# Performance work log

Measured on AMD Instinct MI355X. Metric: run time of the kernel, lower is better.

Reference implementation:

```python
"""Hybrid decoder layer: macaron SwiGLU pair around parallel head groups
(forgetting attention + gated linear attention) with sandwich RMSNorm and
gated per-layer input embeddings.

Inputs:  x (BATCH, SEQ, D_MODEL) float32, p (DEPTH, BATCH, SEQ, 256) float32,
         per-layer weights stacked on a leading DEPTH axis.
Output:  (BATCH, SEQ, D_MODEL).
"""
import jax, jax.numpy as jnp
from jax import lax
import numpy as np

D_MODEL = 4096
BATCH = 1
SEQ = 8192
DEPTH = 1

PLE_DIM = 256
D_FF = 11008
EPS = 1e-6
MACARON_WEIGHT = 0.5
FOX_HEAD_DIM = 128
FOX_WIDTH = D_MODEL // 2
FOX_HEADS = FOX_WIDTH // FOX_HEAD_DIM
Q_BLOCK = 128
GLA_WIDTH = D_MODEL - FOX_WIDTH
GLA_HEADS = 4
GLA_HEAD_V = GLA_WIDTH // GLA_HEADS
GLA_KEY_WIDTH = GLA_WIDTH // 2
GLA_HEAD_K = GLA_KEY_WIDTH // GLA_HEADS
GLA_GATE_RANK = 16
GLA_TAU = 16.0
GLA_CHUNK = 64
IN_SPLIT_SIZES = (FOX_WIDTH, FOX_WIDTH, FOX_WIDTH, FOX_HEADS,
                  GLA_KEY_WIDTH, GLA_KEY_WIDTH, GLA_WIDTH, GLA_WIDTH, GLA_GATE_RANK)
W_IN_COLS = 3 * FOX_WIDTH + FOX_HEADS + 2 * GLA_KEY_WIDTH + 2 * GLA_WIDTH + GLA_GATE_RANK


def rms_norm(x, g):
    xf = x.astype(jnp.float32)
    y = xf * lax.rsqrt(jnp.mean(xf * xf, axis=-1, keepdims=True) + EPS)
    return (y * g.astype(jnp.float32)).astype(x.dtype)


def swiglu(x, w_gate, w_up, w_down):
    return (jax.nn.silu(x @ w_gate) * (x @ w_up)) @ w_down


def forgetting_attention(q, k, v, log_f):
    """Causal softmax attention with logit bias sum_{s<j<=t} log f_j.
    q,k,v: (B,S,H,dh); log_f: (B,S,H) float32. Returns (B,S,H,dh)."""
    B, S, H, dh = q.shape
    n_blk = S // Q_BLOCK
    scale = dh ** -0.5
    qf = jnp.transpose(q, (0, 2, 1, 3)).astype(jnp.float32) * scale
    kf = jnp.transpose(k, (0, 2, 1, 3)).astype(jnp.float32)
    vf = jnp.transpose(v, (0, 2, 1, 3)).astype(jnp.float32)
    c = jnp.transpose(jnp.cumsum(log_f, axis=1), (0, 2, 1))
    k_pos = jnp.arange(S)

    def block(i):
        start = i * Q_BLOCK
        qb = lax.dynamic_slice_in_dim(qf, start, Q_BLOCK, axis=2)
        cb = lax.dynamic_slice_in_dim(c, start, Q_BLOCK, axis=2)
        s = jnp.einsum('bhqd,bhkd->bhqk', qb, kf) + cb[..., :, None] - c[:, :, None, :]
        q_pos = start + jnp.arange(Q_BLOCK)
        s = jnp.where(k_pos[None, :] <= q_pos[:, None], s, -jnp.inf)
        pr = jax.nn.softmax(s, axis=-1)
        return jnp.einsum('bhqk,bhkd->bhqd', pr, vf)

    o = lax.map(block, jnp.arange(n_blk))
    o = jnp.transpose(o, (1, 0, 3, 2, 4)).reshape(B, S, H, dh)
    return o.astype(q.dtype)


def gla_chunked(q, k, v, log_a):
    """Gated linear attention S_t = diag(a_t) S_{t-1} + k_t^T v_t, o_t = q_t S_t,
    evaluated chunk-wise. q,k,log_a: (B,S,H,dk); v: (B,S,H,dv). Returns float32 (B,S,H,dv)."""
    B, S, H, dk = q.shape
    dv = v.shape[-1]
    C = GLA_CHUNK
    n = S // C

    def chunks(t):
        return jnp.transpose(t.astype(jnp.float32).reshape(B, n, C, H, t.shape[-1]), (0, 3, 1, 2, 4))

    qc = chunks(q) * (dk ** -0.5)
    kc = chunks(k)
    vc = chunks(v)
    b = jnp.cumsum(chunks(log_a), axis=3)
    b_last = b[:, :, :, -1:, :]
    q_dec = qc * jnp.exp(b)
    k_inv = kc * jnp.exp(-b)
    k_to_end = kc * jnp.exp(b_last - b)
    causal = jnp.tril(jnp.ones((C, C), dtype=bool))
    A = jnp.where(causal, jnp.einsum('bhnqd,bhnkd->bhnqk', q_dec, k_inv), 0.0)
    o_intra = jnp.einsum('bhnqk,bhnke->bhnqe', A, vc)

    def step(state, inp):
        qd, kd, vv, dl = inp
        o = jnp.einsum('bhcd,bhde->bhce', qd, state)
        state = jnp.exp(dl)[..., None] * state + jnp.einsum('bhcd,bhce->bhde', kd, vv)
        return state, o

    xs = (jnp.transpose(q_dec, (2, 0, 1, 3, 4)),
          jnp.transpose(k_to_end, (2, 0, 1, 3, 4)),
          jnp.transpose(vc, (2, 0, 1, 3, 4)),
          jnp.transpose(b_last[:, :, :, 0, :], (2, 0, 1, 3)))
    state0 = jnp.zeros((B, H, dk, dv), jnp.float32)
    _, o_inter = lax.scan(step, state0, xs)
    o = o_intra + jnp.transpose(o_inter, (1, 2, 0, 3, 4))
    return jnp.transpose(o, (0, 2, 3, 1, 4)).reshape(B, S, H, dv)


def _w(key, shape, fan_in):
    return jax.random.normal(key, shape, jnp.float32) * (fan_in ** -0.5)


def _g(key, shape):
    return 1.0 + 0.02 * jax.random.normal(key, shape, jnp.float32)


def setup_inputs(seed: int = 0) -> dict:
    key = jax.random.key(seed)
    ks = jax.random.split(key, 23)
    L = DEPTH
    return {
        "x": jax.random.normal(ks[0], (BATCH, SEQ, D_MODEL), jnp.float32),
        "p": jax.random.normal(ks[1], (DEPTH, BATCH, SEQ, PLE_DIM), jnp.float32),
        "ffn1_norm_pre": _g(ks[2], (L, D_MODEL)),
        "ffn1_w_gate": _w(ks[3], (L, D_MODEL, D_FF), D_MODEL),
        "ffn1_w_up": _w(ks[4], (L, D_MODEL, D_FF), D_MODEL),
        "ffn1_w_down": _w(ks[5], (L, D_FF, D_MODEL), D_FF),
        "ffn1_norm_post": _g(ks[6], (L, D_MODEL)),
        "mix_norm_pre": _g(ks[7], (L, D_MODEL)),
        "w_in": _w(ks[8], (L, D_MODEL, W_IN_COLS), D_MODEL),
        "fox_b_f": 0.1 * jax.random.normal(ks[9], (L, FOX_HEADS), jnp.float32),
        "gla_w_gate": _w(ks[10], (L, GLA_GATE_RANK, GLA_KEY_WIDTH), GLA_GATE_RANK),
        "gla_b_gate": 0.1 * jax.random.normal(ks[11], (L, GLA_KEY_WIDTH), jnp.float32),
        "gla_norm_g": _g(ks[12], (L, GLA_HEAD_V)),
        "w_o": _w(ks[13], (L, D_MODEL, D_MODEL), D_MODEL),
        "mix_norm_post": _g(ks[14], (L, D_MODEL)),
        "ffn2_norm_pre": _g(ks[15], (L, D_MODEL)),
        "ffn2_w_gate": _w(ks[16], (L, D_MODEL, D_FF), D_MODEL),
        "ffn2_w_up": _w(ks[17], (L, D_MODEL, D_FF), D_MODEL),
        "ffn2_w_down": _w(ks[18], (L, D_FF, D_MODEL), D_FF),
        "ffn2_norm_post": _g(ks[19], (L, D_MODEL)),
        "ple_w_proj": _w(ks[20], (L, PLE_DIM, D_MODEL), PLE_DIM),
        "ple_norm": _g(ks[21], (L, D_MODEL)),
        "ple_w_gate": _w(ks[22], (L, D_MODEL, D_MODEL), D_MODEL),
    }


def reference(x, p, ffn1_norm_pre, ffn1_w_gate, ffn1_w_up, ffn1_w_down, ffn1_norm_post,
              mix_norm_pre, w_in, fox_b_f, gla_w_gate, gla_b_gate, gla_norm_g, w_o, mix_norm_post,
              ffn2_norm_pre, ffn2_w_gate, ffn2_w_up, ffn2_w_down, ffn2_norm_post,
              ple_w_proj, ple_norm, ple_w_gate):
    B, S, _ = x.shape
    offsets = np.cumsum(IN_SPLIT_SIZES)[:-1].tolist()
    h = x
    for i in range(DEPTH):
        f1 = swiglu(rms_norm(h, ffn1_norm_pre[i]), ffn1_w_gate[i], ffn1_w_up[i], ffn1_w_down[i])
        h = h + MACARON_WEIGHT * rms_norm(f1, ffn1_norm_post[i])

        a = rms_norm(h, mix_norm_pre[i])
        proj = a @ w_in[i]
        fq, fk, fv, ff, gq, gk, gv, gr, glr = jnp.split(proj, offsets, axis=-1)

        log_f = jax.nn.log_sigmoid((ff + fox_b_f[i]).astype(jnp.float32))
        o_fox = forgetting_attention(fq.reshape(B, S, FOX_HEADS, FOX_HEAD_DIM),
                                     fk.reshape(B, S, FOX_HEADS, FOX_HEAD_DIM),
                                     fv.reshape(B, S, FOX_HEADS, FOX_HEAD_DIM), log_f)

        log_a = jax.nn.log_sigmoid((glr @ gla_w_gate[i] + gla_b_gate[i]).astype(jnp.float32)) / GLA_TAU
        o_gla = gla_chunked(gq.reshape(B, S, GLA_HEADS, GLA_HEAD_K),
                            gk.reshape(B, S, GLA_HEADS, GLA_HEAD_K),
                            gv.reshape(B, S, GLA_HEADS, GLA_HEAD_V),
                            log_a.reshape(B, S, GLA_HEADS, GLA_HEAD_K))
        o_gla = rms_norm(o_gla, gla_norm_g[i]).astype(h.dtype) * jax.nn.silu(gr).reshape(B, S, GLA_HEADS, GLA_HEAD_V)

        mixed = jnp.concatenate([o_fox.reshape(B, S, FOX_WIDTH).astype(h.dtype),
                                 o_gla.reshape(B, S, GLA_WIDTH)], axis=-1)
        h = h + rms_norm(mixed @ w_o[i], mix_norm_post[i])

        f2 = swiglu(rms_norm(h, ffn2_norm_pre[i]), ffn2_w_gate[i], ffn2_w_up[i], ffn2_w_down[i])
        h = h + MACARON_WEIGHT * rms_norm(f2, ffn2_norm_post[i])

        e = rms_norm(p[i] @ ple_w_proj[i], ple_norm[i])
        h = h + e * jax.nn.sigmoid(h @ ple_w_gate[i])
    return h
```

## Files before the change

kernel.hip:

```cpp
#include <hip/hip_runtime.h>
#include <cstdio>
#include <cstdint>
namespace pg8 {
#define PG8_LAS __attribute__((address_space(3)))
typedef unsigned short bf16_t;
typedef short bf16x8 __attribute__((ext_vector_type(8)));
typedef float f32x4 __attribute__((ext_vector_type(4)));
typedef unsigned u32x4 __attribute__((ext_vector_type(4)));
constexpr int BM = 256, BK = 64, HALF = 128, HTB = HALF * BK * 2  , STAGE_BYTES = 8 * HTB, NXCD = 8, WGM = 8;

__host__ __device__ __forceinline__ int lds_byte(int r, int c) { const int st = (r >> 4) * 2 + (c >> 5), rr = r & 15, cc = c & 31, ob = rr * 64 + cc * 2; return st * 1024 + (ob ^ (((ob >> 9) & 1) << 5)); }
__host__ __device__ __forceinline__ void stage_rc(int b, int& R, int& C) { const int st = b / 1024, sb = b % 1024, swz = sb ^ (((sb >> 9) & 1) << 5); R = (st >> 1) * 16 + swz / 64; C = (st & 1) * 32 + (swz % 64) / 2; }
__host__ __device__ __forceinline__ int perm32(int rho) { const int n = rho >> 4, i = rho & 15; return 8 * (i >> 2) + 4 * n + (i & 3); }

struct Unit { int pm, pn; };
struct Gemm { const bf16_t* A; const bf16_t* Bt; int M, N, K; };

struct StaticOrder {
    int nM, nN, nwg, G, c;
    __host__ __device__ void init(int M, int N, int G_, int c_) { nM = M / BM; nN = N / BM; nwg = nM * nN; G = G_; c = c_; }
    __host__ __device__ bool next(int i, Unit& u) const {
        const long L = (long)i * G + c; if (L >= nwg) return false;
        int wgid = (int)L; { const int q = nwg / NXCD, r = nwg % NXCD, xcd = wgid % NXCD, off = wgid / NXCD; wgid = (xcd < r ? xcd * (q + 1) : r * (q + 1) + (xcd - r) * q) + off; }
        const int nig = WGM * nN, gid = wgid / nig, fm = gid * WGM, gsz = (nM - fm) < WGM ? (nM - fm) : WGM;
// ... 185 lines not shown
                for (int m = 0; m < 4; ++m)
#pragma unroll
                    for (int n = 0; n < 2; ++n) acc[a][b][m][n] = (f32x4){0.f, 0.f, 0.f, 0.f};
        cur = nxt; cA = nA; cB = nB; ++ui;
        if constexpr (ALIGN_EPI) { if (wr == 1) PG8_BAR; }
    }
    PG8_WAIT_V(0);
    if constexpr (!ALIGN_EPI) { if (wr == 0) PG8_BAR; }
    PG8_BAR;
    if constexpr (Epi::AFTER_DRAIN) { E.fused(acc, cur, wr, wc, fr, fq, lds, wid, lane); S.done(cur); }
#undef PG8_SA
#undef PG8_SB
#undef PG8_STAGE
#undef PG8_LDA
#undef PG8_LDB
#undef PG8_MMA
#undef PG8_WAIT_V
#undef PG8_WAIT_L
#undef PG8_BAR
#undef PG8_SCHED
}
}

constexpr int NWAVES = 8;
#ifndef MK_N_LAUNCHES
#define MK_N_LAUNCHES 1
#endif
#ifndef SIMPLE_ATTN
#define SIMPLE_ATTN 0
#endif
#ifndef SIMPLE_GLA
#define SIMPLE_GLA 0
#endif
constexpr int N_PHASES = 14;
constexpr bool ONE_LAUNCH = (MK_N_LAUNCHES == 1);

constexpr int S = 8192, DM = 4096, DFF = 11008, PLE = 256;
constexpr int FH = 16, FD = 128, FW = 2048;
constexpr int GH = 4, GDK = 256, GDV = 512, GKW = 1024, GVW = 2048, GRANK = 16, GC = 64, NCH = S / GC;
constexpr int WIN_COLS = 12320, NWIN = 12288;
constexpr float EPS = 1e-6f;
constexpr float FOX_SCALE = 0.08838834764831845f;

constexpr size_t MiB = 1u << 20;
constexpr size_t WS_CTL = 0, CTL_ZERO_BYTES = 1 * MiB;
constexpr size_t WS_WSK = 1 * MiB;
constexpr size_t WS_WPP = 2 * MiB;
constexpr size_t WS_W1GU = 4 * MiB;
constexpr size_t WS_W1D = 176 * MiB;
constexpr size_t WS_W2GU = 262 * MiB;
constexpr size_t WS_W2D = 434 * MiB;
constexpr size_t WS_WIN = 520 * MiB;
constexpr size_t WS_WO = 616 * MiB;
constexpr size_t WS_WPG = 648 * MiB;
constexpr size_t WS_H = 680 * MiB;
constexpr size_t WS_F = 808 * MiB;
constexpr size_t WS_XN = 936 * MiB;
constexpr size_t WS_MIX = 1000 * MiB;
constexpr size_t WS_ACT = 1064 * MiB;
constexpr size_t WS_Q = 1064 * MiB, WS_K = 1096 * MiB, WS_V = 1128 * MiB;
constexpr size_t WS_GQ = 1160 * MiB, WS_GK = 1176 * MiB;
constexpr size_t WS_GV = 1192 * MiB, WS_GR = 1224 * MiB;
constexpr size_t WS_QDEC = 1256 * MiB, WS_KTE = 1272 * MiB, WS_VT = 1288 * MiB, WS_AM = 1320 * MiB;
constexpr size_t WS_MISC = 1324 * MiB;
constexpr size_t WS_OGLA = 1328 * MiB;
constexpr size_t WS_ERAW = 1256 * MiB;
constexpr size_t WS_PBF = 1392 * MiB;
constexpr size_t WS_END = 1396 * MiB;
static_assert(WS_ERAW + (size_t)S * DM * 4 <= WS_PBF && WS_ACT + (size_t)S * DFF * 2 <= WS_ERAW && WS_OGLA + (size_t)S * GVW * 4 <= WS_PBF, "d_ws map");
constexpr int CW_TMO = 0, CW_CODE = 1;
constexpr int CW_BAR = 4096;

constexpr int RING_OFF = 0, RING_BYTES = 131072;
constexpr int LDS_BYTES = 147456;
constexpr int LDSCTL_OFF = LDS_BYTES - 1024, MISC_OFF = LDSCTL_OFF + 320;

#define GAS __attribute__((address_space(1)))
#define LAS __attribute__((address_space(3)))
typedef unsigned short bf16;
typedef unsigned v4u __attribute__((ext_vector_type(4)));
typedef unsigned v2u __attribute__((ext_vector_type(2)));
typedef float f32x4 __attribute__((ext_vector_type(4)));
typedef float f32x16 __attribute__((ext_vector_type(16)));
typedef short bf16x8 __attribute__((ext_vector_type(8)));
typedef GAS unsigned gu32;
typedef GAS unsigned long long gu64;
#define RLX_AGENT __ATOMIC_RELAXED, __HIP_MEMORY_SCOPE_AGENT
#define LDS_WAIT() asm volatile("s_waitcnt lgkmcnt(0)" ::: "memory")
#define VM_WAIT() asm volatile("s_waitcnt vmcnt(0)" ::: "memory")
__device__ __forceinline__ unsigned f2bf(float f) { unsigned u = __builtin_bit_cast(unsigned, f); return (u + 0x7fffu + ((u >> 16) & 1u)) >> 16; }
__device__ __forceinline__ unsigned pk2(float lo, float hi) { return f2bf(lo) | (f2bf(hi) << 16); }
__device__ __forceinline__ float bf2f(unsigned short b) { return __builtin_bit_cast(float, (unsigned)b << 16); }
__device__ __forceinline__ float bflo(unsigned w) { return __builtin_bit_cast(float, w << 16); }
__device__ __forceinline__ float bfhi(unsigned w) { return __builtin_bit_cast(float, w & 0xffff0000u); }
__device__ __forceinline__ float log_sigmoid_f(float z) { return fminf(z, 0.f) - log1pf(expf(-fabsf(z))); }
#define XB_TMO      128
#define XB_XCNT(j)  (256  + 64 * (j))
#define XB_XSUB(j)  (1280 + 64 * (j))
#define XB_XGEN(j)  (2304 + 64 * (j))
#define XB_TOP      3328
#define XB_TOPGEN   3392
#define XCD_BAR_WORDS 3456
#define XB_SPIN_CAP (1u << 21)

// ... 115 lines not shown
        s2 += (v[j].x * v[j].x + v[j].y * v[j].y) + (v[j].z * v[j].z + v[j].w * v[j].w);
        if ((j & 3) == 3) asm volatile("" ::: "memory"); }
    GAS v2u* o8 = (GAS v2u*)bout + lane;
    if (NORM2) { const float r2 = 1.f / sqrtf(wave_sum(s2) * (1.f / DM) + EPS);
#pragma unroll
        for (int j = 0; j < 16; ++j) { const f32x4 gg = g2r[64 * j]; v2u w; w.x = pk2(v[j].x * r2 * gg.x, v[j].y * r2 * gg.y); w.y = pk2(v[j].z * r2 * gg.z, v[j].w * r2 * gg.w); o8[64 * j] = w;
            if ((j & 7) == 7) asm volatile("" ::: "memory"); } }
    else {
#pragma unroll
        for (int j = 0; j < 16; ++j) { v2u w; w.x = pk2(v[j].x, v[j].y); w.y = pk2(v[j].z, v[j].w); o8[64 * j] = w; } }
}

__device__ __forceinline__ void skinny_gemm(Frame& F, const bf16* XN, const bf16* WSK, float* FFGLR) {
    LAS float* red = (LAS float*)(F.lds + RING_OFF);
    const int r = F.lane & 31, h = F.lane >> 5;
    for (int blk = F.vcu; blk < S / 32; blk += F.G) {
        const bf16* ap = XN + (size_t)(blk * 32 + r) * DM + F.wave * 512 + 8 * h; const bf16* bp = WSK + (size_t)r * DM + F.wave * 512 + 8 * h;
        f32x16 acc = {};
#pragma unroll 8
        for (int ks = 0; ks < 32; ++ks) { const bf16x8 a = *(const GAS bf16x8*)(ap + ks * 16), b = *(const GAS bf16x8*)(bp + ks * 16);
            acc = __builtin_amdgcn_mfma_f32_32x32x16_bf16(a, b, acc, 0, 0, 0); }
        __syncthreads();
#pragma unroll
        for (int i = 0; i < 16; ++i) red[(F.wave * 32 + ((i & 3) + 8 * (i >> 2) + 4 * h)) * 33 + r] = acc[i];
        __syncthreads();
        for (int e = F.tid; e < 1024; e += NWAVES * 64) { const int row = e >> 5, col = e & 31; float s = 0.f;
#pragma unroll
            for (int w = 0; w < 8; ++w) s += red[(w * 32 + row) * 33 + col];
            FFGLR[(size_t)(blk * 32 + row) * 32 + col] = s; }
    }
    __syncthreads();
}

constexpr float CF_SCALE = SIMPLE_ATTN ? 1.0f : 11.313708498984761f;
__device__ __forceinline__ void fox_prep(Frame& F, const float* FFGLR, const float* bfv, float* cf) {
    LAS float* sc = (LAS float*)(F.lds + RING_OFF);
    for (int hd = F.vcu; hd < FH; hd += F.G) {
        const float b = bfv[hd]; const int t0 = F.tid * 16; float v[16]; float run = 0.f;
#pragma unroll
        for (int j = 0; j < 16; ++j) { run += log_sigmoid_f(FFGLR[(size_t)(t0 + j) * 32 + hd] + b); v[j] = run; }
        float inc = run;
#pragma unroll
        for (int o = 1; o < 64; o <<= 1) { const float n = __shfl_up(inc, o); if (F.lane >= o) inc += n; }
        __syncthreads();
        if (F.lane == 63) sc[512 + F.wave] = inc;
        __syncthreads();
        float woff = 0.f;
        for (int w = 0; w < F.wave; ++w) woff += sc[512 + w];
        const float excl = woff + inc - run;
#pragma unroll
        for (int j = 0; j < 16; ++j) cf[(size_t)hd * S + t0 + j] = (v[j] + excl) * CF_SCALE;
    }
    __syncthreads();
}

#if SIMPLE_ATTN
__device__ __forceinline__ void attn_simple(Frame& F, const bf16* Q, const bf16* K, const bf16* V, const float* cf, bf16* MIX) {
    LAS unsigned char* kt = F.lds + RING_OFF; LAS unsigned char* vt = kt + 16384; LAS float* ck = (LAS float*)(vt + 16384);
    const int row = F.tid >> 3, part = F.tid & 7;
    for (int item = F.vcu; item < FH * (S / 64); item += F.G) {
        const int hd = item & 15, qb = (S / 64 - 1) - (item >> 4), qrow = qb * 64 + row;
        float q[16], o[16]; float m = -1e30f, l = 0.f;
        { const GAS v4u* qp = (const GAS v4u*)(Q + ((size_t)hd * S + qrow) * FD + part * 16); const v4u a = qp[0], b = qp[1];
          const unsigned w[8] = {a.x, a.y, a.z, a.w, b.x, b.y, b.z, b.w};
#pragma unroll
          for (int j = 0; j < 8; ++j) { q[2 * j] = bflo(w[j]) * FOX_SCALE; q[2 * j + 1] = bfhi(w[j]) * FOX_SCALE; } }
// ... 272 lines not shown
#pragma unroll
    for (int r = 0; r < 16; ++r) rli[r] = __builtin_amdgcn_rcpf(li_l[crow(r, hi)]);
    bf16* Ow = B.O + cur.hd * D + (size_t)(cur.P0 + wid * QBLK) * LDO;
#pragma unroll
    for (int r = 0; r < 16; ++r) { const int orow = crow(r, hi);
#pragma unroll
        for (int d0 = 0; d0 < 4; ++d0) { const float v = o[d0][r] * rli[r];
            const float vn = __shfl_xor(v, 1);
            if ((r32 & 1) == 0) *(unsigned*)(Ow + (size_t)orow * LDO + d0 * 32 + r32) = cvtpk(v, vn); } }
    SBAR();
#pragma unroll
    for (int d0 = 0; d0 < 8; ++d0) *(bf16x8*)(Qw + KSWZ(r32, ((d0 & 3) * 16 + hi * 8) * 2) + (d0 >> 2) * 128) = qt[d0];
    __syncthreads();
#undef RESC
#undef KBASE
#undef MASKT
#undef SEAM_K0
#undef HALF_STEP
}
#undef ROW
#undef VMW
#undef VMWN
#undef SLOAD_H
#undef CLOAD
#undef SWRITE_HK
#undef SWRITE_HV
#undef SWRITE_H
#undef KSWZ
#undef SBAR
}
#endif

#if !SIMPLE_ATTN
__device__ __forceinline__ fa::BlockRef fox_ref(int item, int pass) {
    const int y = item & 15, qb = pass ? 31 - y : y; fa::BlockRef r; r.hd = item >> 4; r.P0 = qb * fa::QB; r.jlo = 0;
    return r;
}
__device__ __forceinline__ void fox_phase(Frame& F, char* lds, const bf16* Q, const bf16* K, const bf16* V, const float* CS, bf16* MIX) {
    constexpr int NITEMS = FH * 16;
    int item = F.vcu; if (item >= NITEMS) return;
    int pass = 0;
    const fa::Bases B{Q, K, V, CS, MIX};
    fa::BlockRef cur = fox_ref(item, 0);
    fa::Seam Sm;
    fa::fox_prime(B, cur, lds, Sm);
    for (;;) {
        const bool more_pass = pass == 0, more_item = item + F.G < NITEMS, last = !more_pass && !more_item;
        int itn = item, passn = pass + 1;
        if (!more_pass) { passn = 0; itn = more_item ? item + F.G : item; }
        const fa::BlockRef nxt = last ? cur : fox_ref(itn, passn);
        fa::fox_block(B, cur, nxt, lds, Sm);
        if (last) break;
        cur = nxt; item = itn; pass = passn;
    }
}
#endif

#if !SIMPLE_GLA
constexpr int GP_GLR = 0, GP_TOT = 4096, GP_QD = 6144, GP_KI = GP_QD + 64 * 528, GP_KET = GP_KI + 64 * 528, GP_AS = GP_KET + 256 * 144, GP_END = GP_AS + 64 * 144;
static_assert(GP_END <= 131072, "gla prep LDS");
__device__ __forceinline__ void gla_prep(Frame& F, const bf16* GQ, const bf16* GK, const bf16* GV, const float* FFGLR, const float* Wg, const float* bg,
                                         bf16* QDF, bf16* KEF, bf16* AMF, bf16* VTF, float* DL) {
    LAS float* glr = (LAS float*)(F.lds + GP_GLR); LAS float* tot = (LAS float*)(F.lds + GP_TOT);
    LAS unsigned char* QD = F.lds + GP_QD; LAS unsigned char* KI = F.lds + GP_KI; LAS unsigned char* KET = F.lds + GP_KET; LAS unsigned char* AS = F.lds + GP_AS;
    const int tid = F.tid, lane = F.lane, r = lane & 31, hh = lane >> 5;
    for (int job = F.vcu; job < NCH * GH; job += F.G) {
        const int n = job >> 2, h = job & 3, t0 = n * GC;
        __syncthreads();
        for (int e = tid; e < 1024; e += NWAVES * 64) glr[e] = FFGLR[(size_t)(t0 + (e >> 4)) * 32 + 16 + (e & 15)];
        {
            const int c = tid, slice = c >> 5, cr = c & 31; const bf16* vp = GV + (size_t)t0 * GVW + h * GDV + c;
            bf16* vo = VTF + ((size_t)((n * 4 + h) * 16 + slice) * 4) * 512 + cr * 8;
#pragma unroll
            for (int ks = 0; ks < 4; ++ks)
#pragma unroll
                for (int half = 0; half < 2; ++half) { unsigned short e[8];
#pragma unroll
                    for (int j = 0; j < 8; ++j) e[j] = vp[(size_t)(16 * ks + 8 * half + j) * GVW];
                    v4u o; o.x = e[0] | ((unsigned)e[1] << 16); o.y = e[2] | ((unsigned)e[3] << 16); o.z = e[4] | ((unsigned)e[5] << 16); o.w = e[6] | ((unsigned)e[7] << 16);
                    *(GAS v4u*)(vo + ks * 512 + half * 256) = o; }
        }
        __syncthreads();
        const int d = tid & 255, th = tid >> 8, col = h * GDK + d;
// ... 95 lines not shown
        GLA_LOAD(A, 0);
        for (int n = 0; n < NCH; n += 2) {
            GLA_LOAD(B, n + 1);
            GLA_STEP(A, n);
            if (n + 2 < NCH) GLA_LOAD(A, n + 2);
            GLA_STEP(B, n + 1);
        }
#undef GLA_LOAD
#undef GLA_STEP
    }
    __syncthreads();
}
#endif

struct Args { const float* in[23]; float* out; unsigned char* ws; int ph_lo, ph_hi, li, pad; };
__global__ void __launch_bounds__(NWAVES * 64, 2) fwd(Args args) {
    extern __shared__ __attribute__((aligned(16))) unsigned char lds[];
    Frame F;
    F.lds = (LAS unsigned char*)lds;
    F.MISC = (volatile LAS unsigned*)(F.lds + MISC_OFF);
    F.tid = threadIdx.x; F.lane = F.tid & 63; F.wave = __builtin_amdgcn_readfirstlane(F.tid >> 6);
    F.G = gridDim.x; { const int bx = blockIdx.x; F.vcu = (F.G % 8 == 0) ? (bx % 8) * (F.G / 8) + bx / 8 : bx; }
    unsigned char* ws = args.ws;
    F.ctl = (gu32*)(ws + WS_CTL);
    for (int u = F.tid; u < (LDS_BYTES - LDSCTL_OFF) / 4; u += NWAVES * 64) ((LAS unsigned*)(F.lds + LDSCTL_OFF))[u] = 0u;
    __syncthreads();
    XcdBarrier bar; bar.bar = (unsigned*)(F.ctl + CW_BAR); bar.x = 0; bar.st = nullptr;
    if (ONE_LAUNCH) bar = xcd_barrier_post((unsigned*)(F.ctl + CW_BAR), F.MISC + 8);
#define GRID_BAR() do { if (ONE_LAUNCH) xcd_barrier(bar); } while (0)
    const int lo = args.ph_lo, hi = args.ph_hi;
#define IN(k) (lo <= (k) && (k) < hi)
#define PHASE_BEGIN() do { int t_ = threadIdx.x; asm volatile("" : "+v"(t_)); F.tid = t_; F.lane = t_ & 63; F.wave = __builtin_amdgcn_readfirstlane(t_ >> 6); } while (0)
#define BOTH(k) (IN(k) && IN((k) + 1))
#define gw (F.vcu * NWAVES + F.wave)
#define NGW (F.G * NWAVES)
    const float* x = args.in[0];
    bf16* W1GU = (bf16*)(ws + WS_W1GU); bf16* W1D = (bf16*)(ws + WS_W1D); bf16* W2GU = (bf16*)(ws + WS_W2GU); bf16* W2D = (bf16*)(ws + WS_W2D);
    bf16* WIN = (bf16*)(ws + WS_WIN); bf16* WSK = (bf16*)(ws + WS_WSK); bf16* WO = (bf16*)(ws + WS_WO); bf16* WPG = (bf16*)(ws + WS_WPG); bf16* WPP = (bf16*)(ws + WS_WPP);
    float* H = (float*)(ws + WS_H); float* Fb = (float*)(ws + WS_F); bf16* XN = (bf16*)(ws + WS_XN); bf16* MIX = (bf16*)(ws + WS_MIX); bf16* ACT = (bf16*)(ws + WS_ACT);
    bf16* Qb = (bf16*)(ws + WS_Q); bf16* Kb = (bf16*)(ws + WS_K); bf16* Vb = (bf16*)(ws + WS_V);
    bf16* GQ = (bf16*)(ws + WS_GQ); bf16* GK = (bf16*)(ws + WS_GK); bf16* GV = (bf16*)(ws + WS_GV); bf16* GR = (bf16*)(ws + WS_GR);
    float* CF = (float*)(ws + WS_MISC); float* FFGLR = (float*)(ws + WS_MISC + 1 * MiB); float* RSTDE = (float*)(ws + WS_WSK + 512 * 1024);
    float* OGLA = (float*)(ws + WS_OGLA); float* ERAW = (float*)(ws + WS_ERAW); bf16* PBF = (bf16*)(ws + WS_PBF);

    if (IN(0)) { PHASE_BEGIN();
        LAS float* scr = (LAS float*)(F.lds + RING_OFF + F.wave * 16384);
        constexpr int I_GU = (DM / 64) * (DFF / 32), I_D = (DFF / 64) * (DM / 32), I_IN = (DM / 64) * (WIN_COLS / 32), I_SQ = (DM / 64) * (DM / 32), I_PP = (PLE / 64) * (DM / 32);
        constexpr int NITEMS = 4 * I_GU + 2 * I_D + I_IN + 2 * I_SQ + I_PP;
        for (int it = gw; it < NITEMS; it += NGW) {
            int r = it;
            if (r < I_GU) { p0_transpose_item(args.in[3], DFF, DM, scr, r / (DFF / 32), r % (DFF / 32), F.lane, RmGateUp{W1GU, 0}); continue; } r -= I_GU;
            if (r < I_GU) { p0_transpose_item(args.in[4], DFF, DM, scr, r / (DFF / 32), r % (DFF / 32), F.lane, RmGateUp{W1GU, 1}); continue; } r -= I_GU;
            if (r < I_D) { p0_transpose_item(args.in[5], DM, DFF, scr, r / (DM / 32), r % (DM / 32), F.lane, RmPlain{W1D, DFF}); continue; } r -= I_D;
            if (r < I_GU) { p0_transpose_item(args.in[16], DFF, DM, scr, r / (DFF / 32), r % (DFF / 32), F.lane, RmGateUp{W2GU, 0}); continue; } r -= I_GU;
            if (r < I_GU) { p0_transpose_item(args.in[17], DFF, DM, scr, r / (DFF / 32), r % (DFF / 32), F.lane, RmGateUp{W2GU, 1}); continue; } r -= I_GU;
            if (r < I_D) { p0_transpose_item(args.in[18], DM, DFF, scr, r / (DM / 32), r % (DM / 32), F.lane, RmPlain{W2D, DFF}); continue; } r -= I_D;
            if (r < I_IN) { p0_transpose_item(args.in[8], WIN_COLS, DM, scr, r / (WIN_COLS / 32), r % (WIN_COLS / 32), F.lane, RmWin{WIN, WSK}); continue; } r -= I_IN;
            if (r < I_SQ) { p0_transpose_item(args.in[13], DM, DM, scr, r / (DM / 32), r % (DM / 32), F.lane, RmPlain{WO, DM}); continue; } r -= I_SQ;
            if (r < I_SQ) { p0_transpose_item(args.in[22], DM, DM, scr, r / (DM / 32), r % (DM / 32), F.lane, RmPlain{WPG, DM}); continue; } r -= I_SQ;
            p0_transpose_item(args.in[20], DM, PLE, scr, r / (DM / 32), r % (DM / 32), F.lane, RmPlain{WPP, PLE});
        }
        for (int m = gw; m < S; m += NGW) norm_row_to_bf16(x + (size_t)m * DM, args.in[2], XN + (size_t)m * DM, F.lane);
        { const float* p = args.in[1]; const int gt = F.vcu * NWAVES * 64 + F.tid, NT = F.G * NWAVES * 64;
          for (int i = gt; i < S * PLE / 4; i += NT) { const f32x4 v = ((const GAS f32x4*)p)[i]; v2u w; w.x = pk2(v.x, v.y); w.y = pk2(v.z, v.w); ((GAS v2u*)PBF)[i] = w; } }
        if (BOTH(0)) GRID_BAR();
    }
    if (IN(1)) { PHASE_BEGIN();
        pg8::Gemm g{XN, W1GU, S, 2 * DFF, DM}; pg8::StaticOrder So; So.init(S, 2 * DFF, F.G, (int)blockIdx.x);
        pg8::EpiSwiGLU E{ACT, DFF};
        pg8::gemm_phase<pg8::EpiSwiGLU, pg8::StaticOrder, true, true>(F.lds + RING_OFF, g, So, E);
        if (BOTH(1)) GRID_BAR();
    }
    if (IN(2)) { PHASE_BEGIN();
        pg8::Gemm g{ACT, W1D, S, DM, DFF}; pg8::StaticOrder So; So.init(S, DM, F.G, (int)blockIdx.x);
        pg8::EpiF32 E{Fb, DM};
        pg8::gemm_phase<pg8::EpiF32, pg8::StaticOrder, true, true>(F.lds + RING_OFF, g, So, E);
        if (BOTH(2)) GRID_BAR();
    }
    if (IN(3)) { PHASE_BEGIN();
        for (int m = gw; m < S; m += NGW) resid_row<true>(Fb + (size_t)m * DM, x + (size_t)m * DM, 0.5f, args.in[6], args.in[7], H + (size_t)m * DM, XN + (size_t)m * DM, F.lane);
        if (BOTH(3)) GRID_BAR();
    }
    if (IN(4)) { PHASE_BEGIN();
        pg8::Gemm g{XN, WIN, S, NWIN, DM}; pg8::StaticOrder So; So.init(S, NWIN, F.G, (int)blockIdx.x);
        pg8::EpiWin E{Qb, S};
        pg8::gemm_phase<pg8::EpiWin, pg8::StaticOrder, true, true>(F.lds + RING_OFF, g, So, E);
        skinny_gemm(F, XN, WSK, FFGLR);
        if (BOTH(4)) GRID_BAR();
    }
    if (IN(5)) { PHASE_BEGIN();
        fox_prep(F, FFGLR, args.in[9], CF);
#if !SIMPLE_GLA
        gla_prep(F, GQ, GK, GV, FFGLR, args.in[10], args.in[11], (bf16*)(ws + WS_QDEC), (bf16*)(ws + WS_KTE), (bf16*)(ws + WS_AM), (bf16*)(ws + WS_VT), (float*)(ws + WS_MISC + 2560 * 1024));
#endif
        if (BOTH(5)) GRID_BAR();
    }
    if (IN(6)) { PHASE_BEGIN();
#if SIMPLE_GLA
        gla_simple(F, GQ, GK, GV, FFGLR, args.in[10], args.in[11], OGLA);
#else
        gla_scan(F, (const bf16*)(ws + WS_QDEC), (const bf16*)(ws + WS_KTE), (const bf16*)(ws + WS_AM), (const bf16*)(ws + WS_VT), (const float*)(ws + WS_MISC + 2560 * 1024), OGLA);
#endif
#if SIMPLE_ATTN
        attn_simple(F, Qb, Kb, Vb, CF, MIX);
#else
        fox_phase(F, (char*)lds + RING_OFF, Qb, Kb, Vb, CF, MIX);
#endif
        if (BOTH(6)) GRID_BAR();
    }
    if (IN(7)) { PHASE_BEGIN();
        gla_post(F, OGLA, GR, args.in[12], MIX);
        if (BOTH(7)) GRID_BAR();
    }
    if (IN(8)) { PHASE_BEGIN();
        pg8::Gemm g{MIX, WO, S, DM, DM}; pg8::StaticOrder So; So.init(S, DM, F.G, (int)blockIdx.x);
        pg8::EpiF32 E{Fb, DM};
        pg8::gemm_phase<pg8::EpiF32, pg8::StaticOrder, true, true>(F.lds + RING_OFF, g, So, E);
        if (BOTH(8)) GRID_BAR();
    }
    if (IN(9)) { PHASE_BEGIN();
        for (int m = gw; m < S; m += NGW) resid_row<true>(Fb + (size_t)m * DM, H + (size_t)m * DM, 1.0f, args.in[14], args.in[15], H + (size_t)m * DM, XN + (size_t)m * DM, F.lane);
        if (BOTH(9)) GRID_BAR();
    }
    if (IN(10)) { PHASE_BEGIN();
        pg8::Gemm g{XN, W2GU, S, 2 * DFF, DM}; pg8::StaticOrder So; So.init(S, 2 * DFF, F.G, (int)blockIdx.x);
        pg8::EpiSwiGLU E{ACT, DFF};
        pg8::gemm_phase<pg8::EpiSwiGLU, pg8::StaticOrder, true, true>(F.lds + RING_OFF, g, So, E);
        if (BOTH(10)) GRID_BAR();
    }
    if (IN(11)) { PHASE_BEGIN();
        { pg8::Gemm g{ACT, W2D, S, DM, DFF}; pg8::StaticOrder So; So.init(S, DM, F.G, (int)blockIdx.x);
          pg8::EpiF32 E{Fb, DM};
          pg8::gemm_phase<pg8::EpiF32, pg8::StaticOrder, true, true>(F.lds + RING_OFF, g, So, E); }
        { pg8::Gemm g{PBF, WPP, S, DM, PLE}; pg8::StaticOrder So; So.init(S, DM, F.G, (int)blockIdx.x);
          pg8::EpiF32 E{ERAW, DM};
          pg8::gemm_phase<pg8::EpiF32, pg8::StaticOrder, true, true>(F.lds + RING_OFF, g, So, E); }
        if (BOTH(11)) GRID_BAR();
    }
    if (IN(12)) { PHASE_BEGIN();
        for (int m = gw; m < S; m += NGW) {
            resid_row<false>(Fb + (size_t)m * DM, H + (size_t)m * DM, 0.5f, args.in[19], args.in[19], H + (size_t)m * DM, XN + (size_t)m * DM, F.lane);
            const GAS f32x4* er = (const GAS f32x4*)(ERAW + (size_t)m * DM) + F.lane; float s = 0.f;
#pragma unroll
            for (int j = 0; j < 16; ++j) { const f32x4 v = er[64 * j]; s += (v.x * v.x + v.y * v.y) + (v.z * v.z + v.w * v.w); }
            s = wave_sum(s); if (F.lane == 0) RSTDE[m] = 1.f / sqrtf(s * (1.f / DM) + EPS);
        }
        if (BOTH(12)) GRID_BAR();
    }
    if (IN(13)) { PHASE_BEGIN();
        pg8::Gemm g{XN, WPG, S, DM, DM}; pg8::StaticOrder So; So.init(S, DM, F.G, (int)blockIdx.x);
        pg8::EpiPleGate E{H, ERAW, RSTDE, args.in[21], args.out, DM};
        pg8::gemm_phase<pg8::EpiPleGate, pg8::StaticOrder, true, true>(F.lds + RING_OFF, g, So, E);
    }
#undef IN
#undef gw
#undef NGW
#undef PHASE_BEGIN
#undef BOTH
#undef GRID_BAR
}

extern "C" void kernel_launch(void* const* d_in, const int* in_sizes, int n_in, void* d_out, int out_size, void* d_ws, size_t ws_size, hipStream_t stream) {
    static int grid = 0;
    if (grid == 0) {
        if (n_in != 23 || in_sizes[0] != S * DM || out_size != S * DM || ws_size < WS_END) {
            fprintf(stderr, "kernel_launch: built for 23 inputs, x/out of %d floats, >= %zu bytes of workspace; got n_in %d, in0 %d, out %d, ws %zu; nothing launched\n", S * DM, (size_t)WS_END, n_in, n_in > 0 ? in_sizes[0] : -1, out_size, ws_size);
            grid = -1; return; }
        int dev = 0, cus = 0, per_cu = 0;
        if (hipGetDevice(&dev) != hipSuccess || hipDeviceGetAttribute(&cus, hipDeviceAttributeMultiprocessorCount, dev) != hipSuccess) { fprintf(stderr, "kernel_launch: device query failed\n"); grid = -1; return; }
        if (hipFuncSetAttribute((const void*)fwd, hipFuncAttributeMaxDynamicSharedMemorySize, LDS_BYTES) != hipSuccess) { fprintf(stderr, "kernel_launch: hipFuncSetAttribute failed\n"); grid = -1; return; }
        if (hipOccupancyMaxActiveBlocksPerMultiprocessor(&per_cu, (const void*)fwd, NWAVES * 64, LDS_BYTES) != hipSuccess || per_cu < 1)
            fprintf(stderr, "kernel_launch: note: occupancy query reports %d workgroups per CU\n", per_cu);
        (void)hipGetLastError();
        grid = cus;
    }
    if (grid < 0) return;
    if (hipMemsetAsync((char*)d_ws + WS_CTL, 0, CTL_ZERO_BYTES, stream) != hipSuccess) { fprintf(stderr, "kernel_launch: hipMemsetAsync failed\n"); return; }
    Args a{};
    for (int i = 0; i < 23; ++i) a.in[i] = (const float*)d_in[i];
    a.out = (float*)d_out; a.ws = (unsigned char*)d_ws;
    if (ONE_LAUNCH) {
        a.ph_lo = 0; a.ph_hi = N_PHASES; a.li = 0;
        hipLaunchKernelGGL(fwd, dim3(grid), dim3(NWAVES * 64), LDS_BYTES, stream, a);
    } else {
        for (int li = 0; li < N_PHASES; ++li) { a.ph_lo = li; a.ph_hi = li + 1; a.li = li;
// ... 6 lines not shown
```

Baseline: 6.168 ms.

## Skip negligible forgetting-attention key blocks using Q/K norm bounds and probe repeats

Computes per-head maximum squared norms of Q and K with atomic max into control memory. Each query block uses these to find the earliest 64-key chunk whose cumulative forget-gate decay, minus a bound on the largest possible logit, is not below a threshold, and starts the attention loop there. Older chunks, whose softmax weights would be vanishingly small, are skipped. Also adds PROBE_REPEAT macros that repeat phases for timing experiments, off by default. The skipping is an approximation whose bound depends on the constant 30, and the new norm pass adds a full read of Q and K.

```diff
diff --git a/kernel.hip b/kernel.hip
--- a/kernel.hip
+++ b/kernel.hip
@@ -241,6 +241,9 @@
 #ifndef SIMPLE_GLA
 #define SIMPLE_GLA 0
 #endif
+#ifndef PROBE_REPEAT
+#define PROBE_REPEAT -1
+#endif
 constexpr int N_PHASES = 14;
 constexpr bool ONE_LAUNCH = (MK_N_LAUNCHES == 1);
 
@@ -279,6 +282,7 @@
 static_assert(WS_ERAW + (size_t)S * DM * 4 <= WS_PBF && WS_ACT + (size_t)S * DFF * 2 <= WS_ERAW && WS_OGLA + (size_t)S * GVW * 4 <= WS_PBF, "d_ws map");
 constexpr int CW_TMO = 0, CW_CODE = 1;
 constexpr int CW_BAR = 4096;
+constexpr int CW_NRM = 2048;
 
 constexpr int RING_OFF = 0, RING_BYTES = 131072;
 constexpr int LDS_BYTES = 147456;
@@ -460,6 +464,20 @@
     __syncthreads();
 }
 
+
+__device__ __forceinline__ void fox_norms(Frame& F, const bf16* Q, const bf16* K, gu32* NRM) {
+    const int gw_ = F.vcu * NWAVES + F.wave, ngw = F.G * NWAVES, sub = F.lane >> 4, l16 = F.lane & 15;
+    for (int hd = 0; hd < FH; ++hd) { float mq = 0.f, mk = 0.f;
+        for (int r0 = gw_ * 4; r0 < S; r0 += ngw * 4) { const size_t o = ((size_t)hd * S + r0 + sub) * FD + l16 * 8;
+            const v4u a = *(const GAS v4u*)(Q + o), b = *(const GAS v4u*)(K + o);
+            float sq = bflo(a.x) * bflo(a.x) + bfhi(a.x) * bfhi(a.x) + bflo(a.y) * bflo(a.y) + bfhi(a.y) * bfhi(a.y) + bflo(a.z) * bflo(a.z) + bfhi(a.z) * bfhi(a.z) + bflo(a.w) * bflo(a.w) + bfhi(a.w) * bfhi(a.w);
+            float sk = bflo(b.x) * bflo(b.x) + bfhi(b.x) * bfhi(b.x) + bflo(b.y) * bflo(b.y) + bfhi(b.y) * bfhi(b.y) + bflo(b.z) * bflo(b.z) + bfhi(b.z) * bfhi(b.z) + bflo(b.w) * bflo(b.w) + bfhi(b.w) * bfhi(b.w);
+#pragma unroll
+            for (int o2 = 1; o2 < 16; o2 <<= 1) { sq += __shfl_xor(sq, o2); sk += __shfl_xor(sk, o2); }
+            mq = fmaxf(mq, sq); mk = fmaxf(mk, sk); }
+        mq = fmaxf(mq, __shfl_xor(mq, 16)); mq = fmaxf(mq, __shfl_xor(mq, 32)); mk = fmaxf(mk, __shfl_xor(mk, 16)); mk = fmaxf(mk, __shfl_xor(mk, 32));
+        if (F.lane == 0) { __hip_atomic_fetch_max(NRM + 2 * hd, __builtin_bit_cast(unsigned, mq), RLX_AGENT); __hip_atomic_fetch_max(NRM + 2 * hd + 1, __builtin_bit_cast(unsigned, mk), RLX_AGENT); } }
+}
 constexpr float CF_SCALE = SIMPLE_ATTN ? 1.0f : 11.313708498984761f;
 __device__ __forceinline__ void fox_prep(Frame& F, const float* FFGLR, const float* bfv, float* cf) {
     LAS float* sc = (LAS float*)(F.lds + RING_OFF);
@@ -798,23 +816,35 @@
 #endif
 
 #if !SIMPLE_ATTN
-__device__ __forceinline__ fa::BlockRef fox_ref(int item, int pass) {
-    const int y = item & 15, qb = pass ? 31 - y : y; fa::BlockRef r; r.hd = item >> 4; r.P0 = qb * fa::QB; r.jlo = 0;
+__device__ __forceinline__ int fox_jlo(const float* CS, const gu32* NRM, int hd, int P0, int lane) {
+    const float qm2 = __builtin_bit_cast(float, __hip_atomic_load(NRM + 2 * hd, RLX_AGENT)), km2 = __builtin_bit_cast(float, __hip_atomic_load(NRM + 2 * hd + 1, RLX_AGENT));
+    const float braw = 30.0f * 11.313708498984761f + 2.0f * sqrtf(qm2 * km2) * 1.0001f + 1.0f;
+    const float* c = CS + (size_t)hd * S; const float c0 = c[P0]; const int jd = P0 >> 6;
+    const int j0 = lane, j1 = lane + 64;
+    const bool p0 = j0 <= jd && (c0 - c[64 * (j0 <= jd ? j0 : jd) + 63] > -braw), p1 = j1 <= jd && (c0 - c[64 * (j1 <= jd ? j1 : jd) + 63] > -braw);
+    const unsigned long long b0 = __ballot(p0), b1 = __ballot(p1);
+    int jl = b0 ? __builtin_ctzll(b0) : (b1 ? 64 + __builtin_ctzll(b1) : jd);
+    return __builtin_amdgcn_readfirstlane(jl < jd ? jl : jd);
+}
+__device__ __forceinline__ fa::BlockRef fox_ref(int item, int pass, int jl0, int jl1) {
+    const int y = item & 15, qb = pass ? 31 - y : y; fa::BlockRef r; r.hd = (item >> 4) & 15; r.P0 = qb * fa::QB; r.jlo = pass ? jl1 : jl0;
     return r;
 }
-__device__ __forceinline__ void fox_phase(Frame& F, char* lds, const bf16* Q, const bf16* K, const bf16* V, const float* CS, bf16* MIX) {
-    constexpr int NITEMS = FH * 16;
+__device__ __forceinline__ void fox_phase(Frame& F, char* lds, const bf16* Q, const bf16* K, const bf16* V, const float* CS, const gu32* NRM, bf16* MIX) {
+    constexpr int NITEMS = FH * 16 * (PROBE_REPEAT == 61 ? 2 : 1);
     int item = F.vcu; if (item >= NITEMS) return;
     int pass = 0;
     const fa::Bases B{Q, K, V, CS, MIX};
-    fa::BlockRef cur = fox_ref(item, 0);
+    int jl0 = fox_jlo(CS, NRM, (item >> 4) & 15, (item & 15) * fa::QB, F.lane), jl1 = fox_jlo(CS, NRM, (item >> 4) & 15, (31 - (item & 15)) * fa::QB, F.lane);
+    fa::BlockRef cur = fox_ref(item, 0, jl0, jl1);
     fa::Seam Sm;
     fa::fox_prime(B, cur, lds, Sm);
     for (;;) {
         const bool more_pass = pass == 0, more_item = item + F.G < NITEMS, last = !more_pass && !more_item;
         int itn = item, passn = pass + 1;
-        if (!more_pass) { passn = 0; itn = more_item ? item + F.G : item; }
-        const fa::BlockRef nxt = last ? cur : fox_ref(itn, passn);
+        if (!more_pass) { passn = 0; itn = more_item ? item + F.G : item;
+            if (more_item) { jl0 = fox_jlo(CS, NRM, (itn >> 4) & 15, (itn & 15) * fa::QB, F.lane); jl1 = fox_jlo(CS, NRM, (itn >> 4) & 15, (31 - (itn & 15)) * fa::QB, F.lane); } }
+        const fa::BlockRef nxt = last ? cur : fox_ref(itn, passn, jl0, jl1);
         fa::fox_block(B, cur, nxt, lds, Sm);
         if (last) break;
         cur = nxt; item = itn; pass = passn;
@@ -976,6 +1006,7 @@
 #define IN(k) (lo <= (k) && (k) < hi)
 #define PHASE_BEGIN() do { int t_ = threadIdx.x; asm volatile("" : "+v"(t_)); F.tid = t_; F.lane = t_ & 63; F.wave = __builtin_amdgcn_readfirstlane(t_ >> 6); } while (0)
 #define BOTH(k) (IN(k) && IN((k) + 1))
+#define REP(k) for (int rep_ = 0; rep_ < ((PROBE_REPEAT) == (k) ? 2 : 1); ++rep_)
 #define gw (F.vcu * NWAVES + F.wave)
 #define NGW (F.G * NWAVES)
     const float* x = args.in[0];
@@ -987,7 +1018,7 @@
     float* CF = (float*)(ws + WS_MISC); float* FFGLR = (float*)(ws + WS_MISC + 1 * MiB); float* RSTDE = (float*)(ws + WS_WSK + 512 * 1024);
     float* OGLA = (float*)(ws + WS_OGLA); float* ERAW = (float*)(ws + WS_ERAW); bf16* PBF = (bf16*)(ws + WS_PBF);
 
-    if (IN(0)) { PHASE_BEGIN();
+    if (IN(0)) { PHASE_BEGIN(); REP(0) {
         LAS float* scr = (LAS float*)(F.lds + RING_OFF + F.wave * 16384);
         constexpr int I_GU = (DM / 64) * (DFF / 32), I_D = (DFF / 64) * (DM / 32), I_IN = (DM / 64) * (WIN_COLS / 32), I_SQ = (DM / 64) * (DM / 32), I_PP = (PLE / 64) * (DM / 32);
         constexpr int NITEMS = 4 * I_GU + 2 * I_D + I_IN + 2 * I_SQ + I_PP;
@@ -1007,81 +1038,99 @@
         for (int m = gw; m < S; m += NGW) norm_row_to_bf16(x + (size_t)m * DM, args.in[2], XN + (size_t)m * DM, F.lane);
         { const float* p = args.in[1]; const int gt = F.vcu * NWAVES * 64 + F.tid, NT = F.G * NWAVES * 64;
           for (int i = gt; i < S * PLE / 4; i += NT) { const f32x4 v = ((const GAS f32x4*)p)[i]; v2u w; w.x = pk2(v.x, v.y); w.y = pk2(v.z, v.w); ((GAS v2u*)PBF)[i] = w; } }
+        }
         if (BOTH(0)) GRID_BAR();
     }
-    if (IN(1)) { PHASE_BEGIN();
+    if (IN(1)) { PHASE_BEGIN(); REP(1) {
         pg8::Gemm g{XN, W1GU, S, 2 * DFF, DM}; pg8::StaticOrder So; So.init(S, 2 * DFF, F.G, (int)blockIdx.x);
         pg8::EpiSwiGLU E{ACT, DFF};
         pg8::gemm_phase<pg8::EpiSwiGLU, pg8::StaticOrder, true, true>(F.lds + RING_OFF, g, So, E);
+        }
         if (BOTH(1)) GRID_BAR();
     }
-    if (IN(2)) { PHASE_BEGIN();
+    if (IN(2)) { PHASE_BEGIN(); REP(2) {
         pg8::Gemm g{ACT, W1D, S, DM, DFF}; pg8::StaticOrder So; So.init(S, DM, F.G, (int)blockIdx.x);
         pg8::EpiF32 E{Fb, DM};
         pg8::gemm_phase<pg8::EpiF32, pg8::StaticOrder, true, true>(F.lds + RING_OFF, g, So, E);
+        }
         if (BOTH(2)) GRID_BAR();
     }
-    if (IN(3)) { PHASE_BEGIN();
+    if (IN(3)) { PHASE_BEGIN(); REP(3) {
         for (int m = gw; m < S; m += NGW) resid_row<true>(Fb + (size_t)m * DM, x + (size_t)m * DM, 0.5f, args.in[6], args.in[7], H + (size_t)m * DM, XN + (size_t)m * DM, F.lane);
+        }
         if (BOTH(3)) GRID_BAR();
     }
-    if (IN(4)) { PHASE_BEGIN();
+    if (IN(4)) { PHASE_BEGIN(); REP(4) {
         pg8::Gemm g{XN, WIN, S, NWIN, DM}; pg8::StaticOrder So; So.init(S, NWIN, F.G, (int)blockIdx.x);
         pg8::EpiWin E{Qb, S};
         pg8::gemm_phase<pg8::EpiWin, pg8::StaticOrder, true, true>(F.lds + RING_OFF, g, So, E);
         skinny_gemm(F, XN, WSK, FFGLR);
+        }
         if (BOTH(4)) GRID_BAR();
     }
-    if (IN(5)) { PHASE_BEGIN();
+    if (IN(5)) { PHASE_BEGIN(); REP(5) {
         fox_prep(F, FFGLR, args.in[9], CF);
+#if !SIMPLE_ATTN
+        fox_norms(F, Qb, Kb, F.ctl + CW_NRM);
+#endif
 #if !SIMPLE_GLA
         gla_prep(F, GQ, GK, GV, FFGLR, args.in[10], args.in[11], (bf16*)(ws + WS_QDEC), (bf16*)(ws + WS_KTE), (bf16*)(ws + WS_AM), (bf16*)(ws + WS_VT), (float*)(ws + WS_MISC + 2560 * 1024));
 #endif
+        }
         if (BOTH(5)) GRID_BAR();
     }
-    if (IN(6)) { PHASE_BEGIN();
+    if (IN(6)) { PHASE_BEGIN(); REP(6) {
 #if SIMPLE_GLA
         gla_simple(F, GQ, GK, GV, FFGLR, args.in[10], args.in[11], OGLA);
 #else
         gla_scan(F, (const bf16*)(ws + WS_QDEC), (const bf16*)(ws + WS_KTE), (const bf16*)(ws + WS_AM), (const bf16*)(ws + WS_VT), (const float*)(ws + WS_MISC + 2560 * 1024), OGLA);
+#if PROBE_REPEAT == 60
+        gla_scan(F, (const bf16*)(ws + WS_QDEC), (const bf16*)(ws + WS_KTE), (const bf16*)(ws + WS_AM), (const bf16*)(ws + WS_VT), (const float*)(ws + WS_MISC + 2560 * 1024), OGLA);
+#endif
 #endif
 #if SIMPLE_ATTN
         attn_simple(F, Qb, Kb, Vb, CF, MIX);
 #else
-        fox_phase(F, (char*)lds + RING_OFF, Qb, Kb, Vb, CF, MIX);
-#endif
+        fox_phase(F, (char*)lds + RING_OFF, Qb, Kb, Vb, CF, (const gu32*)(F.ctl + CW_NRM), MIX);
+#endif
+        }
         if (BOTH(6)) GRID_BAR();
     }
-    if (IN(7)) { PHASE_BEGIN();
+    if (IN(7)) { PHASE_BEGIN(); REP(7) {
         gla_post(F, OGLA, GR, args.in[12], MIX);
+        }
         if (BOTH(7)) GRID_BAR();
     }
-    if (IN(8)) { PHASE_BEGIN();
+    if (IN(8)) { PHASE_BEGIN(); REP(8) {
         pg8::Gemm g{MIX, WO, S, DM, DM}; pg8::StaticOrder So; So.init(S, DM, F.G, (int)blockIdx.x);
         pg8::EpiF32 E{Fb, DM};
         pg8::gemm_phase<pg8::EpiF32, pg8::StaticOrder, true, true>(F.lds + RING_OFF, g, So, E);
+        }
         if (BOTH(8)) GRID_BAR();
     }
-    if (IN(9)) { PHASE_BEGIN();
+    if (IN(9)) { PHASE_BEGIN(); REP(9) {
         for (int m = gw; m < S; m += NGW) resid_row<true>(Fb + (size_t)m * DM, H + (size_t)m * DM, 1.0f, args.in[14], args.in[15], H + (size_t)m * DM, XN + (size_t)m * DM, F.lane);
+        }
         if (BOTH(9)) GRID_BAR();
     }
-    if (IN(10)) { PHASE_BEGIN();
+    if (IN(10)) { PHASE_BEGIN(); REP(10) {
         pg8::Gemm g{XN, W2GU, S, 2 * DFF, DM}; pg8::StaticOrder So; So.init(S, 2 * DFF, F.G, (int)blockIdx.x);
         pg8::EpiSwiGLU E{ACT, DFF};
         pg8::gemm_phase<pg8::EpiSwiGLU, pg8::StaticOrder, true, true>(F.lds + RING_OFF, g, So, E);
+        }
         if (BOTH(10)) GRID_BAR();
     }
-    if (IN(11)) { PHASE_BEGIN();
+    if (IN(11)) { PHASE_BEGIN(); REP(11) {
         { pg8::Gemm g{ACT, W2D, S, DM, DFF}; pg8::StaticOrder So; So.init(S, DM, F.G, (int)blockIdx.x);
           pg8::EpiF32 E{Fb, DM};
           pg8::gemm_phase<pg8::EpiF32, pg8::StaticOrder, true, true>(F.lds + RING_OFF, g, So, E); }
         { pg8::Gemm g{PBF, WPP, S, DM, PLE}; pg8::StaticOrder So; So.init(S, DM, F.G, (int)blockIdx.x);
           pg8::EpiF32 E{ERAW, DM};
           pg8::gemm_phase<pg8::EpiF32, pg8::StaticOrder, true, true>(F.lds + RING_OFF, g, So, E); }
+        }
         if (BOTH(11)) GRID_BAR();
     }
-    if (IN(12)) { PHASE_BEGIN();
+    if (IN(12)) { PHASE_BEGIN(); REP(12) {
         for (int m = gw; m < S; m += NGW) {
             resid_row<false>(Fb + (size_t)m * DM, H + (size_t)m * DM, 0.5f, args.in[19], args.in[19], H + (size_t)m * DM, XN + (size_t)m * DM, F.lane);
             const GAS f32x4* er = (const GAS f32x4*)(ERAW + (size_t)m * DM) + F.lane; float s = 0.f;
@@ -1089,12 +1138,14 @@
             for (int j = 0; j < 16; ++j) { const f32x4 v = er[64 * j]; s += (v.x * v.x + v.y * v.y) + (v.z * v.z + v.w * v.w); }
             s = wave_sum(s); if (F.lane == 0) RSTDE[m] = 1.f / sqrtf(s * (1.f / DM) + EPS);
         }
+        }
         if (BOTH(12)) GRID_BAR();
     }
-    if (IN(13)) { PHASE_BEGIN();
+    if (IN(13)) { PHASE_BEGIN(); REP(13) {
         pg8::Gemm g{XN, WPG, S, DM, DM}; pg8::StaticOrder So; So.init(S, DM, F.G, (int)blockIdx.x);
         pg8::EpiPleGate E{H, ERAW, RSTDE, args.in[21], args.out, DM};
         pg8::gemm_phase<pg8::EpiPleGate, pg8::StaticOrder, true, true>(F.lds + RING_OFF, g, So, E);
+        }
     }
 #undef IN
 #undef gw
```

Result: no change. 6.094 ms (-1.2%).
